# Kernel optimization log

Measured on AMD Instinct MI355X. Metric: run time of the kernel, lower is better.

The kernel has to match this reference:

```python
"""Two-layer conditioned hybrid decoder trunk.

Layer 0 (even): adaLN-modulated RMSNorm, then ONE combined input projection
whose columns are split between a short gated convolution mixer (A, 8 channel
groups of 64) and an HGRN2 gated linear recurrence with state expansion
(B, 4 heads, 128x128 state per head, chunkwise form). The two outputs are
concatenated and sent through ONE output projection, followed by a gated
residual add and an adaLN-modulated squared-ReLU MLP.
Layer 1 (odd): adaLN-modulated RMSNorm, gMLP-style chunked spatial gating
(C, 4 head groups, 128x128 causal position-mixing matrix per group), gated
residual add, squared-ReLU MLP. A final RMSNorm closes the trunk.

Inputs: x (BATCH, SEQ, D_MODEL) float32, c (BATCH, D_MODEL) float32, params.
Output: (BATCH, SEQ, D_MODEL).
"""
import jax, jax.numpy as jnp
from jax import lax
import numpy as np

D_MODEL = 1024
BATCH = 8
SEQ = 4096
DEPTH = 2

N_EVEN = (DEPTH + 1) // 2
N_ODD = DEPTH // 2
EPS = 1e-6
A_WIDTH = D_MODEL // 2
CONV_WIDTH = 3
B_WIDTH = D_MODEL // 2
HG_HEADS = 4
HG_DK = B_WIDTH // HG_HEADS
HG_DV = B_WIDTH // HG_HEADS
HG_CHUNK = 64
IN0_SIZES = (A_WIDTH, A_WIDTH, A_WIDTH, B_WIDTH, B_WIDTH, B_WIDTH, B_WIDTH)
IN0_COLS = sum(IN0_SIZES)
IN0_SPLITS = tuple(int(s) for s in np.cumsum(IN0_SIZES)[:-1])
GM_WIDTH = D_MODEL
GM_GROUPS = 4
GM_CHUNK = 128
D_FF = 4 * D_MODEL


def rmsnorm(x, g):
    xf = x.astype(jnp.float32)
    inv = lax.rsqrt(jnp.mean(xf * xf, axis=-1, keepdims=True) + EPS)
    return (xf * inv).astype(x.dtype) * g


def layernorm(x, g, b):
    xf = x.astype(jnp.float32)
    mu = jnp.mean(xf, axis=-1, keepdims=True)
    xc = xf - mu
    inv = lax.rsqrt(jnp.mean(xc * xc, axis=-1, keepdims=True) + EPS)
    return (xc * inv).astype(x.dtype) * g + b


def ada_modulation(c, w, b):
    m = jnp.einsum('bd,de->be', jax.nn.silu(c), w) + b
    return jnp.split(m[:, None, :], 6, axis=-1)


def short_conv_mixer(gate_b, gate_c, h, w_conv, b_conv):
    z = gate_c * h
    s = z.shape[1]
    zp = jnp.pad(z, ((0, 0), (CONV_WIDTH - 1, 0), (0, 0)))
    conv = b_conv
    for tap in range(CONV_WIDTH):
        conv = conv + zp[:, tap:tap + s, :] * w_conv[tap]
    return gate_b * conv


def hgrn2_mixer(q, f_logit, i, g, lower_bound, gain):
    f32 = jnp.float32
    bsz, s, _ = q.shape
    n_chunks = s // HG_CHUNK
    lb = lower_bound.astype(f32)
    f = lb + (1.0 - lb) * jax.nn.sigmoid(f_logit.astype(f32))
    log_f = jnp.log(f)
    k = 1.0 - f

    def to_chunks(t, d):
        return t.reshape(bsz, n_chunks, HG_CHUNK, HG_HEADS, d).transpose(1, 0, 3, 2, 4)

    qc = to_chunks(q.astype(f32), HG_DK)
    kc = to_chunks(k, HG_DK)
    lfc = to_chunks(log_f, HG_DK)
    vc = to_chunks(i.astype(f32), HG_DV)
    causal = jnp.tril(jnp.ones((HG_CHUNK, HG_CHUNK), dtype=bool))[:, :, None]

    def step(state, inp):
        qb, kb, lfb, vb = inp
        cum = jnp.cumsum(lfb, axis=2)
        o_inter = jnp.einsum('bhck,bhkv->bhcv', qb * jnp.exp(cum), state)
        diff = cum[:, :, :, None, :] - cum[:, :, None, :, :]
        decay = jnp.exp(jnp.where(causal, diff, -jnp.inf))
        scores = jnp.einsum('bhtk,bhtsk,bhsk->bhts', qb, decay, kb)
        o_intra = jnp.einsum('bhts,bhsv->bhtv', scores, vb)
        last = cum[:, :, -1:, :]
        k_dec = kb * jnp.exp(last - cum)
        new_state = (jnp.exp(last[:, :, 0, :])[..., None] * state
                     + jnp.einsum('bhck,bhcv->bhkv', k_dec, vb))
        return new_state, o_inter + o_intra

    s0 = jnp.zeros((bsz, HG_HEADS, HG_DK, HG_DV), f32)
    _, o = lax.scan(step, s0, (qc, kc, lfc, vc))
    o = o.transpose(1, 0, 3, 2, 4).reshape(bsz, s, HG_HEADS, HG_DV)
    o = o * lax.rsqrt(jnp.mean(o * o, axis=-1, keepdims=True) + EPS)
    o = o.reshape(bsz, s, HG_HEADS * HG_DV) * gain.astype(f32) * jax.nn.silu(g.astype(f32))
    return o.astype(q.dtype)


def spatial_gating_mixer(z, ln_g, ln_b, w_s, b_s):
    u, v = jnp.split(z, 2, axis=-1)
    v = layernorm(v, ln_g, ln_b)
    bsz, s, e = v.shape
    vc = v.reshape(bsz, s // GM_CHUNK, GM_CHUNK, GM_GROUPS, e // GM_GROUPS)
    mask = jnp.tril(jnp.ones((GM_CHUNK, GM_CHUNK), dtype=w_s.dtype))
    w = w_s * mask
    mixed = jnp.einsum('gts,bnsgd->bntgd', w, vc) + b_s.T[None, None, :, :, None]
    return u * mixed.reshape(bsz, s, e)


def setup_inputs(seed: int = 0) -> dict:
    key = jax.random.key(seed)
    ks = jax.random.split(key, 24)
    nrm = jax.random.normal
    D = D_MODEL
    inp = {}
    inp["x"] = nrm(ks[0], (BATCH, SEQ, D), jnp.float32)
    inp["c"] = nrm(ks[1], (BATCH, D), jnp.float32)
    inp["ada_w"] = nrm(ks[2], (DEPTH, D, 6 * D), jnp.float32) * D ** -0.5
    inp["ada_b"] = nrm(ks[3], (DEPTH, 6 * D), jnp.float32) * 0.02
    inp["norm_mix_g"] = 1.0 + 0.02 * nrm(ks[4], (DEPTH, D), jnp.float32)
    inp["norm_ffn_g"] = 1.0 + 0.02 * nrm(ks[5], (DEPTH, D), jnp.float32)
    inp["w_in0"] = nrm(ks[6], (N_EVEN, D, IN0_COLS), jnp.float32) * D ** -0.5
    inp["conv_w"] = nrm(ks[7], (N_EVEN, CONV_WIDTH, A_WIDTH), jnp.float32) * CONV_WIDTH ** -0.5
    inp["conv_b"] = 0.02 * nrm(ks[8], (N_EVEN, A_WIDTH), jnp.float32)
    inp["hg_lb"] = 0.5 * nrm(ks[9], (DEPTH + 1, B_WIDTH), jnp.float32)
    inp["hg_gain"] = 1.0 + 0.02 * nrm(ks[10], (N_EVEN, B_WIDTH), jnp.float32)
    inp["w_out0"] = nrm(ks[11], (N_EVEN, A_WIDTH + B_WIDTH, D), jnp.float32) * (A_WIDTH + B_WIDTH) ** -0.5
    inp["w_in1"] = nrm(ks[12], (N_ODD, D, 2 * GM_WIDTH), jnp.float32) * D ** -0.5
    inp["b_in1"] = 0.02 * nrm(ks[13], (N_ODD, 2 * GM_WIDTH), jnp.float32)
    inp["gm_ln_g"] = 1.0 + 0.02 * nrm(ks[14], (N_ODD, GM_WIDTH), jnp.float32)
    inp["gm_ln_b"] = 0.02 * nrm(ks[15], (N_ODD, GM_WIDTH), jnp.float32)
    inp["gm_ws"] = nrm(ks[16], (N_ODD, GM_GROUPS, GM_CHUNK, GM_CHUNK), jnp.float32) * GM_CHUNK ** -0.5
    inp["gm_bs"] = 1.0 + 0.02 * nrm(ks[17], (N_ODD, GM_GROUPS, GM_CHUNK), jnp.float32)
    inp["w_out1"] = nrm(ks[18], (N_ODD, GM_WIDTH, D), jnp.float32) * GM_WIDTH ** -0.5
    inp["w_ff1"] = nrm(ks[19], (DEPTH, D, D_FF), jnp.float32) * D ** -0.5
    inp["w_ff2"] = nrm(ks[20], (DEPTH, D_FF, D), jnp.float32) * D_FF ** -0.5
    inp["final_g"] = 1.0 + 0.02 * nrm(ks[21], (D,), jnp.float32)
    return inp


def reference(x, c, ada_w, ada_b, norm_mix_g, norm_ffn_g, w_in0, conv_w, conv_b,
              hg_lb, hg_gain, w_out0, w_in1, b_in1, gm_ln_g, gm_ln_b, gm_ws, gm_bs,
              w_out1, w_ff1, w_ff2, final_g):
    lower_bounds = jnp.cumsum(jax.nn.softmax(hg_lb.astype(jnp.float32), axis=0), axis=0)
    for layer in range(DEPTH):
        sh1, sc1, g1, sh2, sc2, g2 = ada_modulation(c, ada_w[layer], ada_b[layer])
        h = rmsnorm(x, norm_mix_g[layer]) * (1.0 + sc1) + sh1
        j = layer // 2
        if layer % 2 == 0:
            p = jnp.einsum('bsd,de->bse', h, w_in0[j])
            a_b, a_c, a_h, b_q, b_f, b_i, b_g = jnp.split(p, IN0_SPLITS, axis=-1)
            y_a = short_conv_mixer(a_b, a_c, a_h, conv_w[j], conv_b[j])
            y_b = hgrn2_mixer(b_q, b_f, b_i, b_g, lower_bounds[layer], hg_gain[j])
            y = jnp.einsum('bse,ed->bsd', jnp.concatenate([y_a, y_b], axis=-1), w_out0[j])
        else:
            z = jax.nn.gelu(jnp.einsum('bsd,de->bse', h, w_in1[j]) + b_in1[j])
            y = spatial_gating_mixer(z, gm_ln_g[j], gm_ln_b[j], gm_ws[j], gm_bs[j])
            y = jnp.einsum('bse,ed->bsd', y, w_out1[j])
        x = x + g1 * y
        h = rmsnorm(x, norm_ffn_g[layer]) * (1.0 + sc2) + sh2
        hid = jnp.square(jax.nn.relu(jnp.einsum('bsd,df->bsf', h, w_ff1[layer])))
        x = x + g2 * jnp.einsum('bsf,fd->bsd', hid, w_ff2[layer])
    return rmsnorm(x, final_g)
```

## Files before the change

kernel.hip:

```cpp
#include <hip/hip_runtime.h>
#include <hip/hip_cooperative_groups.h>
#include <cstdio>
#include <cstdint>
namespace cg = cooperative_groups;
namespace pg8 {
#define PG8_LAS __attribute__((address_space(3)))
typedef unsigned short bf16_t;
typedef short bf16x8 __attribute__((ext_vector_type(8)));
typedef float f32x4 __attribute__((ext_vector_type(4)));
typedef unsigned u32x4 __attribute__((ext_vector_type(4)));
constexpr int BM = 256, BK = 64, HALF = 128, HTB = HALF * BK * 2  , STAGE_BYTES = 8 * HTB, NXCD = 8, WGM = 8;

__host__ __device__ __forceinline__ int lds_byte(int r, int c) { const int st = (r >> 4) * 2 + (c >> 5), rr = r & 15, cc = c & 31, ob = rr * 64 + cc * 2; return st * 1024 + (ob ^ (((ob >> 9) & 1) << 5)); }
__host__ __device__ __forceinline__ void stage_rc(int b, int& R, int& C) { const int st = b / 1024, sb = b % 1024, swz = sb ^ (((sb >> 9) & 1) << 5); R = (st >> 1) * 16 + swz / 64; C = (st & 1) * 32 + (swz % 64) / 2; }
__host__ __device__ __forceinline__ int perm32(int rho) { const int n = rho >> 4, i = rho & 15; return 8 * (i >> 2) + 4 * n + (i & 3); }

struct Unit { int pm, pn; };
struct Gemm { const bf16_t* A; const bf16_t* Bt; int M, N, K; };

struct StaticOrder {
    int nM, nN, nwg, G, c;
    __host__ __device__ void init(int M, int N, int G_, int c_) { nM = M / BM; nN = N / BM; nwg = nM * nN; G = G_; c = c_; }
    __host__ __device__ bool next(int i, Unit& u) const {
        const long L = (long)i * G + c; if (L >= nwg) return false;
// ... 360 lines not shown
}
__device__ __forceinline__ void phase_prologue(const Args& a, LAS unsigned char* lds, int tid, int lane, int wave, int G) {
    LAS float* sc = (LAS float*)lds;
    const float* c = a.in[1];
    for (int i = tid; i < 8192; i += NT) sc[i] = siluf_(c[i]);
    __syncthreads();
    float* modp = (float*)(a.ws + WS_MODP);
    for (int it = blockIdx.x; it < 2 * NCH * 12; it += G) {
        const int l = it / (NCH * 12), r = it % (NCH * 12), ch = r / 12, eb = r % 12, e = eb * 512 + tid;
        const float* w = a.in[2] + ((size_t)l * 1024 + ch * 64) * 6144 + e;
        float acc0 = 0.f, acc1 = 0.f, acc2 = 0.f, acc3 = 0.f, acc4 = 0.f, acc5 = 0.f, acc6 = 0.f, acc7 = 0.f;
        const LAS float* s = sc + ch * 64;
#pragma unroll 16
        for (int d = 0; d < 64; ++d) { const float wv = w[(size_t)d * 6144];
            acc0 += s[d] * wv; acc1 += s[1024 + d] * wv; acc2 += s[2048 + d] * wv; acc3 += s[3072 + d] * wv;
            acc4 += s[4096 + d] * wv; acc5 += s[5120 + d] * wv; acc6 += s[6144 + d] * wv; acc7 += s[7168 + d] * wv; }
        float* o = modp + (size_t)((ch * 2 + l) * 8) * 6144 + e;
        o[0] = acc0; o[6144] = acc1; o[2 * 6144] = acc2; o[3 * 6144] = acc3; o[4 * 6144] = acc4; o[5 * 6144] = acc5; o[6 * 6144] = acc6; o[7 * 6144] = acc7;
    }
    __syncthreads();
    LAS float* scr = (LAS float*)(lds + 32768 + wave * 8704);
    const int gw = blockIdx.x * 8 + wave, NGW = G * 8;
    constexpr int I0 = 1792, I1 = 512, I2 = 1024, I3 = 512, I4 = 2048, I5 = 2048;
    constexpr int NITEMS = I0 + I1 + I2 + I3 + 2 * I4 + 2 * I5;
    for (int it = gw; it < NITEMS; it += NGW) {
        int r = it;
        if (r < I0) { transpose_item(a.in[6], 1024, NIN0, (bf16*)(a.ws + WS_WIN0), scr, r, lane); continue; } r -= I0;
        if (r < I1) { transpose_item(a.in[11], 1024, 1024, (bf16*)(a.ws + WS_WOUT0), scr, r, lane); continue; } r -= I1;
        if (r < I2) { transpose_item(a.in[12], 1024, NIN1, (bf16*)(a.ws + WS_WIN1), scr, r, lane); continue; } r -= I2;
        if (r < I3) { transpose_item(a.in[18], 1024, 1024, (bf16*)(a.ws + WS_WOUT1), scr, r, lane); continue; } r -= I3;
        if (r < 2 * I4) { const int l = r / I4; transpose_item(a.in[19] + (size_t)l * 1024 * 4096, 1024, 4096, (bf16*)(a.ws + WS_WFF1) + (size_t)l * 4096 * 1024, scr, r % I4, lane); continue; } r -= 2 * I4;
        { const int l = r / I5; transpose_item(a.in[20] + (size_t)l * 4096 * 1024, 4096, 1024, (bf16*)(a.ws + WS_WFF2) + (size_t)l * 1024 * 4096, scr, r % I5, lane); }
    }
}

template <bool PARTIAL>
__device__ __forceinline__ float modval(const Args& a, int l, int b, int idx) {
    if (PARTIAL) {
        const float* modp = (const float*)(a.ws + WS_MODP);
        float s = a.in[3][l * 6144 + idx];
#pragma unroll
        for (int ch = 0; ch < NCH; ++ch) s += modp[(size_t)((ch * 2 + l) * 8 + b) * 6144 + idx];
        return s;
    } else {
        return ((const float*)(a.ws + WS_MODF))[(size_t)(l * 8 + b) * 6144 + idx];
    }
}
template <bool PARTIAL>
__device__ __forceinline__ void phase_norm(const Args& a, LAS unsigned char* lds, const float* xsrc, const float* gvec, int l, int jshift, int jscale, int tid, int lane, int wave, int G) {
    bf16* h = (bf16*)(a.ws + WS_H);
    if (PARTIAL) {
        float* modf = (float*)(a.ws + WS_MODF);
        for (int i = blockIdx.x * NT + tid; i < 2 * 8 * 6144; i += G * NT) { const int ll = i / 49152, bb = (i / 6144) % 8, idx = i % 6144; modf[i] = modval<true>(a, ll, bb, idx); }
    }
    for (int blk = blockIdx.x; blk < 256; blk += G) {
        const int b = blk >> 5;
        f32x4 gs[4], sh[4];
        if (PARTIAL) {
            LAS float* mv = (LAS float*)lds;
            __syncthreads();
#pragma unroll
            for (int i = 0; i < 4; ++i) { const int e = tid + NT * i; mv[e] = modval<true>(a, l, b, (e < 1024 ? jscale * 1024 + e : jshift * 1024 + e - 1024)); }
            __syncthreads();
#pragma unroll
            for (int j = 0; j < 4; ++j) { const int col = lane * 4 + 256 * j;
#pragma unroll
                for (int i = 0; i < 4; ++i) { gs[j][i] = gvec[col + i] * (1.0f + mv[col + i]); sh[j][i] = mv[1024 + col + i]; } }
        } else {
#pragma unroll
        for (int j = 0; j < 4; ++j) { const int col = lane * 4 + 256 * j;
#pragma unroll
            for (int i = 0; i < 4; ++i) { gs[j][i] = gvec[col + i] * (1.0f + modval<PARTIAL>(a, l, b, jscale * 1024 + col + i)); sh[j][i] = modval<PARTIAL>(a, l, b, jshift * 1024 + col + i); } }
        }
        const float* xb = xsrc + (size_t)blk * 128 * 1024;
        f32x4 nx[4];
#pragma unroll
        for (int j = 0; j < 4; ++j) nx[j] = ((const f32x4*)(xb + (size_t)wave * 1024) + lane)[64 * j];
        for (int r = wave; r < 128; r += 8) {
            const size_t m = (size_t)blk * 128 + r;
            f32x4 v[4]; float ss = 0.f;
#pragma unroll
            for (int j = 0; j < 4; ++j) { v[j] = nx[j]; ss += (v[j].x * v[j].x + v[j].y * v[j].y) + (v[j].z * v[j].z + v[j].w * v[j].w); }
            if (r + 8 < 128) {
#pragma unroll
                for (int j = 0; j < 4; ++j) nx[j] = ((const f32x4*)(xb + (size_t)(r + 8) * 1024) + lane)[64 * j];
            }
            const float inv = 1.0f / sqrtf(wave_sum(ss) * (1.0f / 1024.0f) + EPS);
            v2u* o8 = (v2u*)(h + m * 1024) + lane;
#pragma unroll
            for (int j = 0; j < 4; ++j) { const f32x4 o = v[j] * inv * gs[j] + sh[j]; v2u w; w.x = pk2(o.x, o.y); w.y = pk2(o.z, o.w); o8[64 * j] = w; }
        }
    }
}
__device__ __forceinline__ void unpack8(const v4u w, float (&x)[16], int o) {
#pragma unroll
    for (int i = 0; i < 4; ++i) { x[o + 2 * i] = bflo(w[i]); x[o + 2 * i + 1] = bfhi(w[i]); }
}
__device__ __forceinline__ void phase_norm_bf(const Args& a, const float* gvec, int l, int jshift, int jscale, int tid, int lane, int wave, int G) {
    bf16* h = (bf16*)(a.ws + WS_H); const bf16* xr = (const bf16*)(a.ws + WS_XR);
    for (int blk = blockIdx.x; blk < 256; blk += G) {
        const int b = blk >> 5;
        float gs[16], sh[16];
#pragma unroll
        for (int j = 0; j < 2; ++j)
#pragma unroll
            for (int i = 0; i < 8; ++i) { const int col = lane * 8 + 512 * j + i; gs[8 * j + i] = gvec[col] * (1.0f + modval<false>(a, l, b, jscale * 1024 + col)); sh[8 * j + i] = modval<false>(a, l, b, jshift * 1024 + col); }
        const bf16* xb = xr + (size_t)blk * 128 * 1024 + lane * 8;
        v4u n0 = *(const v4u*)(xb + (size_t)wave * 1024), n1 = *(const v4u*)(xb + (size_t)wave * 1024 + 512);
        for (int r = wave; r < 128; r += 8) {
            float x[16]; unpack8(n0, x, 0); unpack8(n1, x, 8);
            if (r + 8 < 128) { n0 = *(const v4u*)(xb + (size_t)(r + 8) * 1024); n1 = *(const v4u*)(xb + (size_t)(r + 8) * 1024 + 512); }
            float ss = 0.f;
#pragma unroll
            for (int i = 0; i < 16; ++i) ss += x[i] * x[i];
            const float inv = 1.0f / sqrtf(wave_sum(ss) * (1.0f / 1024.0f) + EPS);
            bf16* ho = h + ((size_t)blk * 128 + r) * 1024 + lane * 8;
#pragma unroll
            for (int j = 0; j < 2; ++j) { v4u w;
#pragma unroll
                for (int i = 0; i < 4; ++i) w[i] = pk2(x[8 * j + 2 * i] * inv * gs[8 * j + 2 * i] + sh[8 * j + 2 * i], x[8 * j + 2 * i + 1] * inv * gs[8 * j + 2 * i + 1] + sh[8 * j + 2 * i + 1]);
                *(v4u*)(ho + 512 * j) = w; }
        }
    }
}
__device__ __forceinline__ void phase_final_norm(const Args& a, int lane, int wave, int G) {
    const float* g = a.in[21]; const bf16* xr = (const bf16*)(a.ws + WS_XR);
    float gs[16];
#pragma unroll
    for (int j = 0; j < 2; ++j)
#pragma unroll
        for (int i = 0; i < 8; ++i) gs[8 * j + i] = g[lane * 8 + 512 * j + i];
    int m = blockIdx.x * 8 + wave;
    v4u n0 = (v4u){0u, 0u, 0u, 0u}, n1 = n0;
    if (m < M) { n0 = *(const v4u*)(xr + (size_t)m * 1024 + lane * 8); n1 = *(const v4u*)(xr + (size_t)m * 1024 + lane * 8 + 512); }
    for (; m < M; m += G * 8) {
        float x[16]; unpack8(n0, x, 0); unpack8(n1, x, 8);
        if (m + G * 8 < M) { n0 = *(const v4u*)(xr + (size_t)(m + G * 8) * 1024 + lane * 8); n1 = *(const v4u*)(xr + (size_t)(m + G * 8) * 1024 + lane * 8 + 512); }
        float ss = 0.f;
#pragma unroll
        for (int i = 0; i < 16; ++i) ss += x[i] * x[i];
        const float inv = 1.0f / sqrtf(wave_sum(ss) * (1.0f / 1024.0f) + EPS);
        float* o = a.out + (size_t)m * 1024 + lane * 8;
#pragma unroll
        for (int j = 0; j < 2; ++j) {
            *(f32x4*)(o + 512 * j) = (f32x4){x[8 * j] * inv * gs[8 * j], x[8 * j + 1] * inv * gs[8 * j + 1], x[8 * j + 2] * inv * gs[8 * j + 2], x[8 * j + 3] * inv * gs[8 * j + 3]};
            *(f32x4*)(o + 512 * j + 4) = (f32x4){x[8 * j + 4] * inv * gs[8 * j + 4], x[8 * j + 5] * inv * gs[8 * j + 5], x[8 * j + 6] * inv * gs[8 * j + 6], x[8 * j + 7] * inv * gs[8 * j + 7]};
        }
    }
}

__device__ __forceinline__ void conv_mixer(const Args& a, int tid, int G) {
    const bf16* p = (const bf16*)(a.ws + WS_P); bf16* y = (bf16*)(a.ws + WS_H);
    const float* cw = a.in[7]; const float* cb = a.in[8];
    for (int it = blockIdx.x * NT + tid; it < M * 64; it += G * NT) {
        const int m = it >> 6, c0 = (it & 63) * 8, t = m & (SEQ - 1);
        const bf16* pr = p + (size_t)m * NIN0 + c0;
        float conv[8];
#pragma unroll
        for (int i = 0; i < 8; ++i) conv[i] = cb[c0 + i];
#pragma unroll
        for (int tap = 0; tap < 3; ++tap) {
            const int dt = 2 - tap;
            if (t - dt >= 0) {
                const v4u cc = *(const v4u*)(pr - (size_t)dt * NIN0 + 512), hh = *(const v4u*)(pr - (size_t)dt * NIN0 + 1024);
#pragma unroll
                for (int i = 0; i < 4; ++i) {
                    conv[2 * i] += cw[tap * 512 + c0 + 2 * i] * (bflo(cc[i]) * bflo(hh[i]));
                    conv[2 * i + 1] += cw[tap * 512 + c0 + 2 * i + 1] * (bfhi(cc[i]) * bfhi(hh[i]));
                }
            }
        }
        const v4u bb = *(const v4u*)pr;
        v4u o;
#pragma unroll
        for (int i = 0; i < 4; ++i) o[i] = pk2(bflo(bb[i]) * conv[2 * i], bfhi(bb[i]) * conv[2 * i + 1]);
        *(v4u*)(y + (size_t)m * 1024 + c0) = o;
    }
}
constexpr int HP = 272;
constexpr int HG_SEG = 0, HG_QD = 2048, HG_QR = 19456, HG_KR = 36864, HG_V = 54272, HG_S = 71680, HG_P = 106496, HG_O = 19456;
constexpr int PP = 144;
constexpr int OP = 528;
__device__ __forceinline__ void hg_cum(const Args& a, LAS unsigned char* lds, int tid, int m0, int h, float (&cum)[16], float (&kk)[16], float& mid, float& last) {
    const int k = tid & 127, seg = tid >> 7, ch = h * 128 + k;
    const float* lbp = a.in[9];
    const float l0 = lbp[ch], l1 = lbp[512 + ch], l2 = lbp[1024 + ch], mx = fmaxf(l0, fmaxf(l1, l2));
    const float e0 = __expf(l0 - mx), e1 = __expf(l1 - mx), e2 = __expf(l2 - mx), lb = e0 / (e0 + e1 + e2);
    const bf16* p = (const bf16*)(a.ws + WS_P) + (size_t)(m0 + seg * 16) * NIN0 + 2048 + ch;
    float run = 0.f;
#pragma unroll
    for (int i = 0; i < 16; ++i) { const float x = bf2f(p[(size_t)i * NIN0]); const float f = lb + (1.0f - lb) * sigmoidf_(x); run += __logf(f); cum[i] = run; kk[i] = 1.0f - f; }
    LAS float* st = (LAS float*)(lds + HG_SEG);
    st[seg * 128 + k] = run;
    __syncthreads();
    const float s0 = st[k], s1 = st[128 + k], s2 = st[256 + k], s3 = st[384 + k];
    const float off = seg == 0 ? 0.f : (seg == 1 ? s0 : (seg == 2 ? s0 + s1 : s0 + s1 + s2));
    mid = s0 + s1; last = (s0 + s1) + (s2 + s3);
#pragma unroll
    for (int i = 0; i < 16; ++i) cum[i] += off;
}
__device__ __forceinline__ void load_tile128(LAS unsigned char* dst, const bf16* src, size_t src_pitch, int rows, int tid) {
    for (int id = tid; id < rows * 16; id += NT) { const int r = id >> 4, c = id & 15; *(LAS v4u*)(dst + r * HP + c * 16) = *(const v4u*)(src + (size_t)r * src_pitch + c * 8); }
}
template <int N16> __device__ __forceinline__ void tile_ld(v4u (&t)[N16], const bf16* src, size_t src_pitch, int tid) {
#pragma unroll
    for (int i = 0; i < N16; ++i) { const int id = tid + NT * i, r = id >> 4, c = id & 15; t[i] = *(const v4u*)(src + (size_t)r * src_pitch + c * 8); }
}
template <int N16> __device__ __forceinline__ void tile_st(const v4u (&t)[N16], LAS unsigned char* dst, int tid) {
#pragma unroll
    for (int i = 0; i < N16; ++i) { const int id = tid + NT * i, r = id >> 4, c = id & 15; *(LAS v4u*)(dst + r * HP + c * 16) = t[i]; }
}
__device__ __forceinline__ void hg_pass_a(const Args& a, LAS unsigned char* lds, int tid, int lane, int wave, int G) {
    const bf16* p = (const bf16*)(a.ws + WS_P);
    bf16* loc = (bf16*)a.out; float* dec = (float*)(a.ws + WS_DEC);
    for (int unit = blockIdx.x; unit < 2048; unit += G) {
        const int b = unit >> 8, h = (unit >> 6) & 3, c = unit & 63, m0 = b * SEQ + c * 64;
        v4u vt[2]; tile_ld<2>(vt, p + (size_t)m0 * NIN0 + 2560 + h * 128, NIN0, tid);
        float cum[16], kk[16], mid, last;
        hg_cum(a, lds, tid, m0, h, cum, kk, mid, last);
        const int k = tid & 127, seg = tid >> 7;
#pragma unroll
        for (int i = 0; i < 16; ++i) *(LAS unsigned short*)(lds + HG_KR + (seg * 16 + i) * HP + k * 2) = f2bf(kk[i] * __expf(last - cum[i]));
        if (seg == 0) dec[unit * 128 + k] = __expf(last);
        tile_st<2>(vt, lds + HG_V, tid);
        __syncthreads();
        f32x4 acc[8];
#pragma unroll
        for (int n = 0; n < 8; ++n) acc[n] = (f32x4){0.f, 0.f, 0.f, 0.f};
#pragma unroll
        for (int ks = 0; ks < 2; ++ks) {
            const bf16x8 B = trfrag(lds + HG_KR, HP, 32 * ks, 16 * wave, lane);
#pragma unroll
            for (int n = 0; n < 8; ++n) { const bf16x8 A = trfrag(lds + HG_V, HP, 32 * ks, 16 * n, lane); acc[n] = MFMA16(A, B, acc[n]); }
        }
        const int fr = lane & 15, fq = lane >> 4;
        bf16* lo = loc + (size_t)unit * 16384 + (16 * wave + fr) * 128 + 4 * fq;
#pragma unroll
        for (int n = 0; n < 8; ++n) { v2u w; w.x = pk2(acc[n][0], acc[n][1]); w.y = pk2(acc[n][2], acc[n][3]); *(v2u*)(lo + 16 * n) = w; }
        __syncthreads();
    }
}
__device__ __forceinline__ void hg_pass_b(const Args& a, int tid, int G) {
    const bf16* loc = (const bf16*)a.out; const float* dec = (const float*)(a.ws + WS_DEC); bf16* st = (bf16*)(a.ws + WS_S);
    for (int idx = blockIdx.x * NT + tid; idx < 32 * 128 * 32; idx += G * NT) {
        const int bh = idx >> 12, k = (idx >> 5) & 127, v4 = idx & 31;
        f32x4 S = (f32x4){0.f, 0.f, 0.f, 0.f};
        const size_t e0 = (size_t)bh * 64 * 16384 + k * 128 + v4 * 4;
#pragma unroll 16
        for (int c = 0; c < 64; ++c) {
            const v2u Lw = *(const v2u*)(loc + e0 + (size_t)c * 16384); const float d = dec[(bh * 64 + c) * 128 + k];
            const f32x4 L = (f32x4){bflo(Lw.x), bfhi(Lw.x), bflo(Lw.y), bfhi(Lw.y)};
            v2u w; w.x = pk2(S.x, S.y); w.y = pk2(S.z, S.w);
            *(v2u*)(st + e0 + (size_t)c * 16384) = w;
            S = S * d + L;
        }
    }
}
__device__ __forceinline__ void hg_pass_c(const Args& a, LAS unsigned char* lds, int tid, int lane, int wave, int G) {
    const bf16* p = (const bf16*)(a.ws + WS_P); const bf16* stg = (const bf16*)(a.ws + WS_S); bf16* y = (bf16*)(a.ws + WS_H);
    const float* gain = a.in[10];
    const int fr = lane & 15, fq = lane >> 4;
    for (int unit = blockIdx.x; unit < 2048; unit += G) {
        const int b = unit >> 8, h = (unit >> 6) & 3, c = unit & 63, m0 = b * SEQ + c * 64;
        v4u vt[2], stt4[4];
        tile_ld<2>(vt, p + (size_t)m0 * NIN0 + 2560 + h * 128, NIN0, tid);
        tile_ld<4>(stt4, stg + (size_t)unit * 16384, 128, tid);
        {
            const int k = tid & 127, seg = tid >> 7;
            const bf16* qp = p + (size_t)(m0 + seg * 16) * NIN0 + 1536 + h * 128 + k;
            unsigned short qraw[16];
#pragma unroll
            for (int i = 0; i < 16; ++i) qraw[i] = qp[(size_t)i * NIN0];
            float cum[16], kk[16], mid, last;
            hg_cum(a, lds, tid, m0, h, cum, kk, mid, last);
#pragma unroll
            for (int i = 0; i < 16; ++i) {
                const float q = bf2f(qraw[i]);
                const int o = (seg * 16 + i) * HP + k * 2;
                *(LAS unsigned short*)(lds + HG_QD + o) = f2bf(q * __expf(cum[i]));
                *(LAS unsigned short*)(lds + HG_QR + o) = f2bf(q * __expf(fminf(cum[i] - mid, 80.f)));
                *(LAS unsigned short*)(lds + HG_KR + o) = f2bf(kk[i] * __expf(fminf(mid - cum[i], 80.f)));
            }
        }
        tile_st<2>(vt, lds + HG_V, tid);
        tile_st<4>(stt4, lds + HG_S, tid);
        __syncthreads();
        {
            const int tt = wave >> 1;
#pragma unroll
            for (int j = 0; j < 2; ++j) {
                const int stl = (wave & 1) * 2 + j;
                f32x4 sc = (f32x4){0.f, 0.f, 0.f, 0.f};
                if (stl <= tt) {
#pragma unroll
                    for (int ks = 0; ks < 4; ++ks) sc = MFMA16(rowfrag(lds + HG_QR, HP, 16 * tt, 32 * ks, fr, fq), rowfrag(lds + HG_KR, HP, 16 * stl, 32 * ks, fr, fq), sc);
                }
#pragma unroll
                for (int r = 0; r < 4; ++r) { const int t = 16 * tt + 4 * fq + r, s = 16 * stl + fr;
                    *(LAS unsigned short*)(lds + HG_P + t * PP + s * 2) = f2bf(s <= t ? sc[r] : 0.f); }
            }
        }
        __syncthreads();
        {
            const int tt = wave >> 1, n0 = (wave & 1) * 4;
            f32x4 acc[4];
#pragma unroll
            for (int n = 0; n < 4; ++n) acc[n] = (f32x4){0.f, 0.f, 0.f, 0.f};
#pragma unroll
            for (int ks = 0; ks < 4; ++ks) { const bf16x8 A = rowfrag(lds + HG_QD, HP, 16 * tt, 32 * ks, fr, fq);
#pragma unroll
                for (int n = 0; n < 4; ++n) acc[n] = MFMA16(A, trfrag(lds + HG_S, HP, 32 * ks, 16 * (n0 + n), lane), acc[n]); }
#pragma unroll
            for (int ks = 0; ks < 2; ++ks) { const bf16x8 A = rowfrag(lds + HG_P, PP, 16 * tt, 32 * ks, fr, fq);
#pragma unroll
                for (int n = 0; n < 4; ++n) acc[n] = MFMA16(A, trfrag(lds + HG_V, HP, 32 * ks, 16 * (n0 + n), lane), acc[n]); }
#pragma unroll
            for (int n = 0; n < 4; ++n)
#pragma unroll
                for (int r = 0; r < 4; ++r) *(LAS float*)(lds + HG_O + (16 * tt + 4 * fq + r) * OP + (16 * (n0 + n) + fr) * 4) = acc[n][r];
        }
        __syncthreads();
        {
            const int t = tid >> 3, part = tid & 7, v0 = part * 16;
            f32x4 o[4]; float ss = 0.f;
#pragma unroll
            for (int j = 0; j < 4; ++j) { o[j] = *(LAS const f32x4*)(lds + HG_O + t * OP + (v0 + 4 * j) * 4); ss += (o[j].x * o[j].x + o[j].y * o[j].y) + (o[j].z * o[j].z + o[j].w * o[j].w); }
            ss += __shfl_xor(ss, 1); ss += __shfl_xor(ss, 2); ss += __shfl_xor(ss, 4);
            const float inv = 1.0f / sqrtf(ss * (1.0f / 128.0f) + EPS);
            const bf16* gp = p + (size_t)(m0 + t) * NIN0 + 3072 + h * 128 + v0;
            const v4u g0 = *(const v4u*)gp, g1 = *(const v4u*)(gp + 8);
            const float* gn = gain + h * 128 + v0;
            v4u w0, w1;
#pragma unroll
            for (int i = 0; i < 4; ++i) {
                const float ga = bflo(g0[i]), gb = bfhi(g0[i]), gc = bflo(g1[i]), gd = bfhi(g1[i]);
                const int e = 2 * i;
                const float oa = o[e >> 2][e & 3], ob = o[(e + 1) >> 2][(e + 1) & 3], oc = o[(8 + e) >> 2][(8 + e) & 3], od = o[(9 + e) >> 2][(9 + e) & 3];
                w0[i] = pk2(oa * inv * gn[e] * siluf_(ga), ob * inv * gn[e + 1] * siluf_(gb));
                w1[i] = pk2(oc * inv * gn[8 + e] * siluf_(gc), od * inv * gn[9 + e] * siluf_(gd));
            }
            bf16* yo = y + (size_t)(m0 + t) * 1024 + 512 + h * 128 + v0;
            *(v4u*)yo = w0; *(v4u*)(yo + 8) = w1;
        }
        __syncthreads();
    }
}

constexpr int SG_STAT = 0, SG_W = 1024, SG_V = 35840, SGVP = 528;
__device__ __forceinline__ void phase_sgu(const Args& a, LAS unsigned char* lds, int tid, int lane, int wave, int G) {
    const bf16* z = (const bf16*)(a.ws + WS_P); bf16* y = (bf16*)(a.ws + WS_H);
    const float* lng = a.in[14]; const float* lnb = a.in[15]; const float* ws = a.in[16]; const float* bs = a.in[17];
    const int fr = lane & 15, fq = lane >> 4;
    for (int unit = blockIdx.x; unit < 256; unit += G) {
        const int m0 = unit * 128;
        LAS float* stt = (LAS float*)(lds + SG_STAT);
        {
            const bf16* vb = z + (size_t)m0 * NIN1 + 1024 + lane * 8;
            v4u a0 = *(const v4u*)(vb + (size_t)wave * NIN1), a1 = *(const v4u*)(vb + (size_t)wave * NIN1 + 512);
            for (int r = wave; r < 128; r += 8) {
                float x[16]; unpack8(a0, x, 0); unpack8(a1, x, 8);
                if (r + 8 < 128) { a0 = *(const v4u*)(vb + (size_t)(r + 8) * NIN1); a1 = *(const v4u*)(vb + (size_t)(r + 8) * NIN1 + 512); }
                float s = 0.f, q = 0.f;
#pragma unroll
                for (int i = 0; i < 16; ++i) { s += x[i]; q += x[i] * x[i]; }
#pragma unroll
                for (int o = 1; o < 64; o <<= 1) { s += __shfl_xor(s, o); q += __shfl_xor(q, o); }
                const float mean = s * (1.0f / 1024.0f);
                const float var = fmaxf(q * (1.0f / 1024.0f) - mean * mean, 0.f);
                if (lane == 0) { stt[2 * r] = mean; stt[2 * r + 1] = 1.0f / sqrtf(var + EPS); }
            }
        }
        __syncthreads();
        for (int g = 0; g < 4; ++g) {
            {
                const int t = tid >> 2, s0 = (tid & 3) * 32;
                const float* wr = ws + (size_t)g * 16384 + t * 128 + s0;
#pragma unroll
                for (int j = 0; j < 4; ++j) {
                    const f32x4 w0 = *(const f32x4*)(wr + 8 * j), w1 = *(const f32x4*)(wr + 8 * j + 4);
                    const int s = s0 + 8 * j;
                    v4u o;
                    o.x = pk2(s + 0 <= t ? w0.x : 0.f, s + 1 <= t ? w0.y : 0.f); o.y = pk2(s + 2 <= t ? w0.z : 0.f, s + 3 <= t ? w0.w : 0.f);
                    o.z = pk2(s + 4 <= t ? w1.x : 0.f, s + 5 <= t ? w1.y : 0.f); o.w = pk2(s + 6 <= t ? w1.z : 0.f, s + 7 <= t ? w1.w : 0.f);
                    *(LAS v4u*)(lds + SG_W + t * HP + s * 2) = o;
                }
            }
#pragma unroll 2
            for (int i = 0; i < 8; ++i) {
                const int id = tid + NT * i, s = id >> 5, dc = (id & 31) * 8, col = g * 256 + dc;
                const v4u vv = *(const v4u*)(z + (size_t)(m0 + s) * NIN1 + 1024 + col);
                const float mean = stt[2 * s], rstd = stt[2 * s + 1];
                const f32x4 g0 = *(const f32x4*)(lng + col), g1 = *(const f32x4*)(lng + col + 4), b0 = *(const f32x4*)(lnb + col), b1 = *(const f32x4*)(lnb + col + 4);
                v4u o;
                o.x = pk2((bflo(vv.x) - mean) * rstd * g0.x + b0.x, (bfhi(vv.x) - mean) * rstd * g0.y + b0.y);
                o.y = pk2((bflo(vv.y) - mean) * rstd * g0.z + b0.z, (bfhi(vv.y) - mean) * rstd * g0.w + b0.w);
                o.z = pk2((bflo(vv.z) - mean) * rstd * g1.x + b1.x, (bfhi(vv.z) - mean) * rstd * g1.y + b1.y);
                o.w = pk2((bflo(vv.w) - mean) * rstd * g1.z + b1.z, (bfhi(vv.w) - mean) * rstd * g1.w + b1.w);
                *(LAS v4u*)(lds + SG_V + s * SGVP + dc * 2) = o;
            }
            __syncthreads();
            f32x4 acc[16];
#pragma unroll
            for (int n = 0; n < 16; ++n) acc[n] = (f32x4){0.f, 0.f, 0.f, 0.f};
            for (int ks = 0; ks < 4; ++ks) {
                if (32 * ks > 16 * wave + 15) break;
                const bf16x8 A = rowfrag(lds + SG_W, HP, 16 * wave, 32 * ks, fr, fq);
#pragma unroll
                for (int n = 0; n < 16; ++n) acc[n] = MFMA16(A, trfrag(lds + SG_V, SGVP, 32 * ks, 16 * n, lane), acc[n]);
            }
            __syncthreads();
#pragma unroll
            for (int r = 0; r < 4; ++r) {
                const int t = 16 * wave + 4 * fq + r; const float bsv = bs[g * 128 + t];
#pragma unroll
                for (int n = 0; n < 16; ++n) *(LAS unsigned short*)(lds + SG_V + t * SGVP + (16 * n + fr) * 2) = f2bf(acc[n][r] + bsv);
            }
            __syncthreads();
#pragma unroll 4
            for (int i = 0; i < 8; ++i) {
                const int id = tid + NT * i, t = id >> 5, dc = (id & 31) * 8;
                const v4u mx = *(LAS const v4u*)(lds + SG_V + t * SGVP + dc * 2);
                const v4u uu = *(const v4u*)(z + (size_t)(m0 + t) * NIN1 + g * 256 + dc);
                v4u o;
#pragma unroll
                for (int j = 0; j < 4; ++j) o[j] = pk2(bflo(mx[j]) * bflo(uu[j]), bfhi(mx[j]) * bfhi(uu[j]));
                *(v4u*)(y + (size_t)(m0 + t) * 1024 + g * 256 + dc) = o;
            }
            __syncthreads();
        }
    }
}

#ifndef MK_N_LAUNCHES
#define MK_N_LAUNCHES 1
#endif

__global__ void __launch_bounds__(512, 2) fwd(Args a) {
    extern __shared__ __attribute__((aligned(16))) unsigned char lds_raw[];
    LAS unsigned char* lds = (LAS unsigned char*)lds_raw;
    cg::grid_group grid = cg::this_grid();
    volatile LAS unsigned* MISC = (volatile LAS unsigned*)(lds + MISC_OFF);
    if (threadIdx.x < 16) MISC[threadIdx.x] = 0u;
    __syncthreads();
    const XcdBarrier xbar = xcd_barrier_post((unsigned*)(a.ws + WS_BAR), MISC + 8);
    const int lo = a.ph_lo, hi = a.ph_hi;
#define IN(k) (lo <= (k) && (k) < hi)
#ifndef DBL_MASK
#define DBL_MASK 0
#endif
#define REP(k) _Pragma("unroll 1") for (int rep_ = 0; rep_ <= ((DBL_MASK >> (k)) & 1); ++rep_)
#define SEAM(k) do { if (IN(k) && IN((k) + 1)) { xcd_barrier(xbar); } } while (0)
#define PHASE_VARS int tid = threadIdx.x; asm volatile("" : "+v"(tid)); int G = gridDim.x; asm volatile("" : "+s"(G)); \
    const int lane = tid & 63, wave = __builtin_amdgcn_readfirstlane(tid >> 6); (void)lane; (void)wave; \
    bf16* const H = (bf16*)(a.ws + WS_H); bf16* const P = (bf16*)(a.ws + WS_P); const float* const modf = (const float*)(a.ws + WS_MODF); (void)H; (void)P; (void)modf;
#define GEMM_RES(ph, l, ffn) if (IN(ph)) REP(ph) { PHASE_VARS \
        const bf16* Bt = (ffn) ? (const bf16*)(a.ws + WS_WFF2) + (size_t)(l) * 1024 * 4096 : (const bf16*)(a.ws + ((l) ? WS_WOUT1 : WS_WOUT0)); \
        pg8::Gemm g{(ffn) ? P : H, Bt, M, 1024, (ffn) ? 4096 : 1024}; pg8::StaticOrder S; S.init(M, 1024, G, (int)blockIdx.x); \
        if ((ph) == 6) { pg8::EpiResGateBf<true> E{a.in[0], (bf16*)(a.ws + WS_XR), modf + (size_t)(l) * 8 * 6144 + ((ffn) ? 5 : 2) * 1024}; \
            pg8::gemm_phase<pg8::EpiResGateBf<true>, pg8::StaticOrder, false, true>(lds, g, S, E); } \
        else { pg8::EpiResGateBf<false> E{a.ws + WS_XR, (bf16*)(a.ws + WS_XR), modf + (size_t)(l) * 8 * 6144 + ((ffn) ? 5 : 2) * 1024}; \
            pg8::gemm_phase<pg8::EpiResGateBf<false>, pg8::StaticOrder, false, true>(lds, g, S, E); } } SEAM(ph);
#define GEMM_FF1(ph, l) if (IN(ph)) REP(ph) { PHASE_VARS \
        pg8::Gemm g{H, (const bf16*)(a.ws + WS_WFF1) + (size_t)(l) * 4096 * 1024, M, FF, 1024}; pg8::StaticOrder S; S.init(M, FF, G, (int)blockIdx.x); \
        pg8::EpiBf16<2> E{P, FF, nullptr}; \
        pg8::gemm_phase<pg8::EpiBf16<2>, pg8::StaticOrder, true, true>(lds, g, S, E); } SEAM(ph);
#define NORM(ph, l, ffn) if (IN(ph)) REP(ph) { PHASE_VARS \
        phase_norm_bf(a, ((ffn) ? a.in[5] : a.in[4]) + (l) * 1024, (l), (ffn) ? 3 : 0, (ffn) ? 4 : 1, tid, lane, wave, G); } SEAM(ph);

    if (a.ph_hi > NPH) grid.sync();
    if (IN(0)) REP(0) { PHASE_VARS phase_prologue(a, lds, tid, lane, wave, G); } SEAM(0);
    if (IN(1)) REP(1) { PHASE_VARS phase_norm<true>(a, lds, a.in[0], a.in[4], 0, 0, 1, tid, lane, wave, G); } SEAM(1);
    if (IN(2)) REP(2) { PHASE_VARS
        pg8::Gemm g{H, (const bf16*)(a.ws + WS_WIN0), M, NIN0, 1024}; pg8::StaticOrder S; S.init(M, NIN0, G, (int)blockIdx.x);
        pg8::EpiBf16<0> E{P, NIN0, nullptr};
        pg8::gemm_phase<pg8::EpiBf16<0>, pg8::StaticOrder, true, true>(lds, g, S, E); } SEAM(2);
    if (IN(3)) REP(3) { PHASE_VARS conv_mixer(a, tid, G); hg_pass_a(a, lds, tid, lane, wave, G); } SEAM(3);
    if (IN(4)) REP(4) { PHASE_VARS hg_pass_b(a, tid, G); } SEAM(4);
    if (IN(5)) REP(5) { PHASE_VARS hg_pass_c(a, lds, tid, lane, wave, G); } SEAM(5);
    GEMM_RES(6, 0, false)
    NORM(7, 0, true)
    GEMM_FF1(8, 0)
    GEMM_RES(9, 0, true)
    NORM(10, 1, false)
// ... 44 lines not shown
```

Baseline: 1.906 ms.

## Prefetch next HGRN2 unit inputs into registers and slide conv window over time

```diff
diff --git a/kernel.hip b/kernel.hip
--- a/kernel.hip
+++ b/kernel.hip
@@ -536,44 +536,46 @@
 __device__ __forceinline__ void conv_mixer(const Args& a, int tid, int G) {
     const bf16* p = (const bf16*)(a.ws + WS_P); bf16* y = (bf16*)(a.ws + WS_H);
     const float* cw = a.in[7]; const float* cb = a.in[8];
-    for (int it = blockIdx.x * NT + tid; it < M * 64; it += G * NT) {
-        const int m = it >> 6, c0 = (it & 63) * 8, t = m & (SEQ - 1);
-        const bf16* pr = p + (size_t)m * NIN0 + c0;
-        float conv[8];
-#pragma unroll
-        for (int i = 0; i < 8; ++i) conv[i] = cb[c0 + i];
-#pragma unroll
-        for (int tap = 0; tap < 3; ++tap) {
-            const int dt = 2 - tap;
-            if (t - dt >= 0) {
-                const v4u cc = *(const v4u*)(pr - (size_t)dt * NIN0 + 512), hh = *(const v4u*)(pr - (size_t)dt * NIN0 + 1024);
-#pragma unroll
-                for (int i = 0; i < 4; ++i) {
-                    conv[2 * i] += cw[tap * 512 + c0 + 2 * i] * (bflo(cc[i]) * bflo(hh[i]));
-                    conv[2 * i + 1] += cw[tap * 512 + c0 + 2 * i + 1] * (bfhi(cc[i]) * bfhi(hh[i]));
-                }
-            }
-        }
-        const v4u bb = *(const v4u*)pr;
-        v4u o;
-#pragma unroll
-        for (int i = 0; i < 4; ++i) o[i] = pk2(bflo(bb[i]) * conv[2 * i], bfhi(bb[i]) * conv[2 * i + 1]);
-        *(v4u*)(y + (size_t)m * 1024 + c0) = o;
+    constexpr int TSEG = 16;
+    for (int it = blockIdx.x * NT + tid; it < (M / TSEG) * 64; it += G * NT) {
+        const int c0 = (it & 63) * 8, mbase = (it >> 6) * TSEG, t0 = mbase & (SEQ - 1);
+        float w0[8], w1[8], w2[8], bb[8], z1[8], z2[8];
+#pragma unroll
+        for (int i = 0; i < 8; ++i) { w0[i] = cw[c0 + i]; w1[i] = cw[512 + c0 + i]; w2[i] = cw[1024 + c0 + i]; bb[i] = cb[c0 + i]; z1[i] = 0.f; z2[i] = 0.f; }
+        const bf16* pr = p + (size_t)mbase * NIN0 + c0;
+        if (t0 >= 2) {
+            const v4u c1 = *(const v4u*)(pr - (size_t)NIN0 + 512), h1 = *(const v4u*)(pr - (size_t)NIN0 + 1024), c2 = *(const v4u*)(pr - (size_t)2 * NIN0 + 512), h2 = *(const v4u*)(pr - (size_t)2 * NIN0 + 1024);
+#pragma unroll
+            for (int i = 0; i < 4; ++i) { z1[2 * i] = bflo(c1[i]) * bflo(h1[i]); z1[2 * i + 1] = bfhi(c1[i]) * bfhi(h1[i]); z2[2 * i] = bflo(c2[i]) * bflo(h2[i]); z2[2 * i + 1] = bfhi(c2[i]) * bfhi(h2[i]); }
+        }
+#pragma unroll 4
+        for (int j = 0; j < TSEG; ++j) {
+            const v4u cc = *(const v4u*)(pr + (size_t)j * NIN0 + 512), hh = *(const v4u*)(pr + (size_t)j * NIN0 + 1024), gb = *(const v4u*)(pr + (size_t)j * NIN0);
+            float z0[8], o[8];
+#pragma unroll
+            for (int i = 0; i < 4; ++i) { z0[2 * i] = bflo(cc[i]) * bflo(hh[i]); z0[2 * i + 1] = bfhi(cc[i]) * bfhi(hh[i]); }
+#pragma unroll
+            for (int i = 0; i < 8; ++i) o[i] = bb[i] + w0[i] * z2[i] + w1[i] * z1[i] + w2[i] * z0[i];
+            v4u w;
+#pragma unroll
+            for (int i = 0; i < 4; ++i) w[i] = pk2(bflo(gb[i]) * o[2 * i], bfhi(gb[i]) * o[2 * i + 1]);
+            *(v4u*)(y + (size_t)(mbase + j) * 1024 + c0) = w;
+#pragma unroll
+            for (int i = 0; i < 8; ++i) { z2[i] = z1[i]; z1[i] = z0[i]; }
+        }
     }
 }
 constexpr int HP = 272;
 constexpr int HG_SEG = 0, HG_QD = 2048, HG_QR = 19456, HG_KR = 36864, HG_V = 54272, HG_S = 71680, HG_P = 106496, HG_O = 19456;
 constexpr int PP = 144;
 constexpr int OP = 528;
-__device__ __forceinline__ void hg_cum(const Args& a, LAS unsigned char* lds, int tid, int m0, int h, float (&cum)[16], float (&kk)[16], float& mid, float& last) {
-    const int k = tid & 127, seg = tid >> 7, ch = h * 128 + k;
-    const float* lbp = a.in[9];
-    const float l0 = lbp[ch], l1 = lbp[512 + ch], l2 = lbp[1024 + ch], mx = fmaxf(l0, fmaxf(l1, l2));
-    const float e0 = __expf(l0 - mx), e1 = __expf(l1 - mx), e2 = __expf(l2 - mx), lb = e0 / (e0 + e1 + e2);
-    const bf16* p = (const bf16*)(a.ws + WS_P) + (size_t)(m0 + seg * 16) * NIN0 + 2048 + ch;
+__device__ __forceinline__ void hg_cum(LAS unsigned char* lds, int tid, const unsigned short (&fraw)[16], const float (&lbl)[3], float (&cum)[16], float (&kk)[16], float& mid, float& last) {
+    const int k = tid & 127, seg = tid >> 7;
+    const float mx = fmaxf(lbl[0], fmaxf(lbl[1], lbl[2]));
+    const float e0 = __expf(lbl[0] - mx), e1 = __expf(lbl[1] - mx), e2 = __expf(lbl[2] - mx), lb = e0 / (e0 + e1 + e2);
     float run = 0.f;
 #pragma unroll
-    for (int i = 0; i < 16; ++i) { const float x = bf2f(p[(size_t)i * NIN0]); const float f = lb + (1.0f - lb) * sigmoidf_(x); run += __logf(f); cum[i] = run; kk[i] = 1.0f - f; }
+    for (int i = 0; i < 16; ++i) { const float x = bf2f(fraw[i]); const float f = lb + (1.0f - lb) * sigmoidf_(x); run += __logf(f); cum[i] = run; kk[i] = 1.0f - f; }
     LAS float* st = (LAS float*)(lds + HG_SEG);
     st[seg * 128 + k] = run;
     __syncthreads();
@@ -583,6 +585,12 @@
 #pragma unroll
     for (int i = 0; i < 16; ++i) cum[i] += off;
 }
+__device__ __forceinline__ void hg_ld_col(unsigned short (&r)[16], const bf16* p, int m0, int col, int tid) {
+    const bf16* q = p + (size_t)(m0 + (tid >> 7) * 16) * NIN0 + col + (tid & 127);
+#pragma unroll
+    for (int i = 0; i < 16; ++i) r[i] = q[(size_t)i * NIN0];
+}
+__device__ __forceinline__ void hg_ld_lb(float (&l)[3], const float* lbp, int h, int tid) { const int ch = h * 128 + (tid & 127); l[0] = lbp[ch]; l[1] = lbp[512 + ch]; l[2] = lbp[1024 + ch]; }
 __device__ __forceinline__ void load_tile128(LAS unsigned char* dst, const bf16* src, size_t src_pitch, int rows, int tid) {
     for (int id = tid; id < rows * 16; id += NT) { const int r = id >> 4, c = id & 15; *(LAS v4u*)(dst + r * HP + c * 16) = *(const v4u*)(src + (size_t)r * src_pitch + c * 8); }
 }
@@ -597,16 +605,25 @@
 __device__ __forceinline__ void hg_pass_a(const Args& a, LAS unsigned char* lds, int tid, int lane, int wave, int G) {
     const bf16* p = (const bf16*)(a.ws + WS_P);
     bf16* loc = (bf16*)a.out; float* dec = (float*)(a.ws + WS_DEC);
+    unsigned short fraw[16]; float lbl[3]; v4u vt[2];
+    if ((int)blockIdx.x < 2048) { const int u0 = blockIdx.x, h0 = (u0 >> 6) & 3, mm = (u0 >> 8) * SEQ + (u0 & 63) * 64;
+        hg_ld_col(fraw, p, mm, 2048 + h0 * 128, tid); hg_ld_lb(lbl, a.in[9], h0, tid); tile_ld<2>(vt, p + (size_t)mm * NIN0 + 2560 + h0 * 128, NIN0, tid); }
     for (int unit = blockIdx.x; unit < 2048; unit += G) {
-        const int b = unit >> 8, h = (unit >> 6) & 3, c = unit & 63, m0 = b * SEQ + c * 64;
-        v4u vt[2]; tile_ld<2>(vt, p + (size_t)m0 * NIN0 + 2560 + h * 128, NIN0, tid);
+        unsigned short nfraw[16]; float nlbl[3]; v4u nvt[2];
+        const int nu = unit + G;
+        if (nu < 2048) { const int h1 = (nu >> 6) & 3, mm = (nu >> 8) * SEQ + (nu & 63) * 64;
+            hg_ld_col(nfraw, p, mm, 2048 + h1 * 128, tid); hg_ld_lb(nlbl, a.in[9], h1, tid); tile_ld<2>(nvt, p + (size_t)mm * NIN0 + 2560 + h1 * 128, NIN0, tid); }
         float cum[16], kk[16], mid, last;
-        hg_cum(a, lds, tid, m0, h, cum, kk, mid, last);
+        hg_cum(lds, tid, fraw, lbl, cum, kk, mid, last);
         const int k = tid & 127, seg = tid >> 7;
 #pragma unroll
         for (int i = 0; i < 16; ++i) *(LAS unsigned short*)(lds + HG_KR + (seg * 16 + i) * HP + k * 2) = f2bf(kk[i] * __expf(last - cum[i]));
         if (seg == 0) dec[unit * 128 + k] = __expf(last);
         tile_st<2>(vt, lds + HG_V, tid);
+        if (nu < 2048) {
+#pragma unroll
+            for (int i = 0; i < 16; ++i) fraw[i] = nfraw[i];
+            lbl[0] = nlbl[0]; lbl[1] = nlbl[1]; lbl[2] = nlbl[2]; vt[0] = nvt[0]; vt[1] = nvt[1]; }
         __syncthreads();
         f32x4 acc[8];
 #pragma unroll
@@ -644,19 +661,22 @@
     const bf16* p = (const bf16*)(a.ws + WS_P); const bf16* stg = (const bf16*)(a.ws + WS_S); bf16* y = (bf16*)(a.ws + WS_H);
     const float* gain = a.in[10];
     const int fr = lane & 15, fq = lane >> 4;
+    unsigned short fraw[16], qraw[16]; float lbl[3]; v4u vt[2], stt4[4], graw[2];
+#define HG_LOAD_C(U, F, Q, L, V, S, GR) do { const int h_ = ((U) >> 6) & 3, mm_ = ((U) >> 8) * SEQ + ((U) & 63) * 64; \
+        hg_ld_col(F, p, mm_, 2048 + h_ * 128, tid); hg_ld_col(Q, p, mm_, 1536 + h_ * 128, tid); hg_ld_lb(L, a.in[9], h_, tid); \
+        tile_ld<2>(V, p + (size_t)mm_ * NIN0 + 2560 + h_ * 128, NIN0, tid); tile_ld<4>(S, stg + (size_t)(U) * 16384, 128, tid); \
+        { const bf16* gp_ = p + (size_t)(mm_ + (tid >> 3)) * NIN0 + 3072 + h_ * 128 + (tid & 7) * 16; GR[0] = *(const v4u*)gp_; GR[1] = *(const v4u*)(gp_ + 8); } } while (0)
+    if ((int)blockIdx.x < 2048) HG_LOAD_C((int)blockIdx.x, fraw, qraw, lbl, vt, stt4, graw);
     for (int unit = blockIdx.x; unit < 2048; unit += G) {
         const int b = unit >> 8, h = (unit >> 6) & 3, c = unit & 63, m0 = b * SEQ + c * 64;
-        v4u vt[2], stt4[4];
-        tile_ld<2>(vt, p + (size_t)m0 * NIN0 + 2560 + h * 128, NIN0, tid);
-        tile_ld<4>(stt4, stg + (size_t)unit * 16384, 128, tid);
+        unsigned short nfraw[16], nqraw[16]; float nlbl[3]; v4u nvt[2], nstt4[4], ngraw[2];
+        const int nu = unit + G;
+        if (nu < 2048) HG_LOAD_C(nu, nfraw, nqraw, nlbl, nvt, nstt4, ngraw);
+        const v4u g0 = graw[0], g1 = graw[1];
         {
             const int k = tid & 127, seg = tid >> 7;
-            const bf16* qp = p + (size_t)(m0 + seg * 16) * NIN0 + 1536 + h * 128 + k;
-            unsigned short qraw[16];
-#pragma unroll
-            for (int i = 0; i < 16; ++i) qraw[i] = qp[(size_t)i * NIN0];
             float cum[16], kk[16], mid, last;
-            hg_cum(a, lds, tid, m0, h, cum, kk, mid, last);
+            hg_cum(lds, tid, fraw, lbl, cum, kk, mid, last);
 #pragma unroll
             for (int i = 0; i < 16; ++i) {
                 const float q = bf2f(qraw[i]);
@@ -668,6 +688,13 @@
         }
         tile_st<2>(vt, lds + HG_V, tid);
         tile_st<4>(stt4, lds + HG_S, tid);
+        if (nu < 2048) {
+#pragma unroll
+            for (int i = 0; i < 16; ++i) { fraw[i] = nfraw[i]; qraw[i] = nqraw[i]; }
+            lbl[0] = nlbl[0]; lbl[1] = nlbl[1]; lbl[2] = nlbl[2]; vt[0] = nvt[0]; vt[1] = nvt[1];
+#pragma unroll
+            for (int i = 0; i < 4; ++i) stt4[i] = nstt4[i];
+            graw[0] = ngraw[0]; graw[1] = ngraw[1]; }
         __syncthreads();
         {
             const int tt = wave >> 1;
@@ -711,8 +738,6 @@
             for (int j = 0; j < 4; ++j) { o[j] = *(LAS const f32x4*)(lds + HG_O + t * OP + (v0 + 4 * j) * 4); ss += (o[j].x * o[j].x + o[j].y * o[j].y) + (o[j].z * o[j].z + o[j].w * o[j].w); }
             ss += __shfl_xor(ss, 1); ss += __shfl_xor(ss, 2); ss += __shfl_xor(ss, 4);
             const float inv = 1.0f / sqrtf(ss * (1.0f / 128.0f) + EPS);
-            const bf16* gp = p + (size_t)(m0 + t) * NIN0 + 3072 + h * 128 + v0;
-            const v4u g0 = *(const v4u*)gp, g1 = *(const v4u*)(gp + 8);
             const float* gn = gain + h * 128 + v0;
             v4u w0, w1;
 #pragma unroll
```

Result: no change. 1.876 ms (-1.6%).
